# Performance work log

Measured on AMD Instinct MI355X. Metric: run time of the kernel, lower is better.

The kernel has to match this reference:

```python
"""Bidirectional hybrid encoder trunk, 2 interleaved layers.

Layer 0: windowed grouped-query attention (|t-s| <= 128) with ALiBi and a learned
per-head sink logit, computed in banded blocks. Layer 1: LongNet-style dilated
sliding-window attention with three (window, dilation) head groups (128,1),
(512,4), (2048,16), keys gathered by stride (residue classes), group outputs
merged per head slot with softmax-denominator weights. Each layer is followed by
a dense SwiGLU FFN. Pre-RMSNorm, plain residual adds, final RMSNorm.

Input  x: (BATCH, SEQ, D_MODEL) float32
Output  : (BATCH, SEQ, D_MODEL)
"""
import jax, jax.numpy as jnp
from jax import lax

D_MODEL = 1024
BATCH = 16
SEQ = 2048
DEPTH = 2

HEAD_DIM = 64
H_A = D_MODEL // HEAD_DIM
KV_A = 4
G_A = H_A // KV_A
WINDOW_A = 128
BLOCK_A = 128
H_B = D_MODEL // HEAD_DIM
DILATED_GROUPS = ((128, 1), (512, 4), (2048, 16))
N_GROUPS_B = len(DILATED_GROUPS)
BLOCK_B = 64
D_FF = -(-8 * D_MODEL // (3 * 256)) * 256
RMS_EPS = 1e-6
NEG = -1e30


def rmsnorm(x, g):
    x32 = x.astype(jnp.float32)
    y = x32 * lax.rsqrt(jnp.mean(x32 * x32, axis=-1, keepdims=True) + RMS_EPS)
    return (y * g.astype(jnp.float32)).astype(x.dtype)


def alibi_slopes(n):
    return 2.0 ** (-8.0 * jnp.arange(1, n + 1, dtype=jnp.float32) / n)


def banded_attention(q, k, v, slopes, dist_unit, window, block):
    """Bidirectional banded softmax attention with ALiBi.
    q: (N, L, Hk, G, dh); k, v: (N, L, Hk, dh); slopes: (Hk, G).
    Query t attends keys s with |s - t| <= window, logit bias -slope * dist_unit * |s - t|.
    Returns out (N, L, Hk, G, dh) and log softmax denominator (N, L, Hk, G) in float32."""
    n, L, hk, g, dh = q.shape
    c = window // block
    nb = -(-L // block)
    lp = nb * block
    kw = (2 * c + 1) * block
    qb = jnp.pad(q, ((0, 0), (0, lp - L), (0, 0), (0, 0), (0, 0))).reshape(n, nb, block, hk, g, dh)
    pad_k = ((0, 0), (window, window + lp - L), (0, 0), (0, 0))
    kb = jnp.pad(k, pad_k).reshape(n, nb + 2 * c, block, hk, dh)
    vb = jnp.pad(v, pad_k).reshape(n, nb + 2 * c, block, hk, dh)
    kwin = jnp.concatenate([kb[:, j:j + nb] for j in range(2 * c + 1)], axis=2)
    vwin = jnp.concatenate([vb[:, j:j + nb] for j in range(2 * c + 1)], axis=2)
    scores = jnp.einsum('nbqhgd,nbkhd->nbhgqk', qb, kwin,
                        preferred_element_type=jnp.float32) * (dh ** -0.5)
    rel = jnp.arange(kw)[None, :] - window - jnp.arange(block)[:, None]
    key_pos = jnp.arange(nb)[:, None] * block - window + jnp.arange(kw)[None, :]
    valid = (jnp.abs(rel)[None] <= window) & ((key_pos >= 0) & (key_pos < L))[:, None, :]
    dist = jnp.abs(rel).astype(jnp.float32) * dist_unit
    scores = scores - slopes.astype(jnp.float32)[:, :, None, None] * dist
    scores = jnp.where(valid[None, :, None, None], scores, NEG)
    m = jnp.max(scores, axis=-1)
    p = jnp.exp(scores - m[..., None])
    den = jnp.sum(p, axis=-1)
    lse = m + jnp.log(den)
    out = jnp.einsum('nbhgqk,nbkhd->nbqhgd', p.astype(v.dtype), vwin,
                     preferred_element_type=jnp.float32)
    out = out / jnp.moveaxis(den, -1, 2)[..., None]
    out = out.reshape(n, lp, hk, g, dh)[:, :L]
    lse = jnp.moveaxis(lse, -1, 2).reshape(n, lp, hk, g)[:, :L]
    return out.astype(q.dtype), lse


def window_gqa_sink(h, w_qkv, w_out, sink):
    """h: (B, S, D) -> (B, S, D). Windowed GQA, ALiBi, per-head sink logit."""
    b, s, _ = h.shape
    qkv = h @ w_qkv
    q = qkv[..., :H_A * HEAD_DIM].reshape(b, s, KV_A, G_A, HEAD_DIM)
    k = qkv[..., H_A * HEAD_DIM:(H_A + KV_A) * HEAD_DIM].reshape(b, s, KV_A, HEAD_DIM)
    v = qkv[..., (H_A + KV_A) * HEAD_DIM:].reshape(b, s, KV_A, HEAD_DIM)
    slopes = alibi_slopes(H_A).reshape(KV_A, G_A)
    o, lse = banded_attention(q, k, v, slopes, 1, WINDOW_A, BLOCK_A)
    o = o * jax.nn.sigmoid(lse - sink.astype(jnp.float32).reshape(KV_A, G_A))[..., None]
    return o.astype(h.dtype).reshape(b, s, H_A * HEAD_DIM) @ w_out


def to_residue(t, dil):
    b, s, hh, dh = t.shape
    return t.reshape(b, s // dil, dil, hh, dh).transpose(0, 2, 1, 3, 4).reshape(b * dil, s // dil, hh, dh)


def from_residue(t, b, dil):
    rest = t.shape[2:]
    L = t.shape[1]
    t = t.reshape((b, dil, L) + rest)
    t = jnp.swapaxes(t, 1, 2)
    return t.reshape((b, L * dil) + rest)


def dilated_mixture_attention(h, w_qkv, w_out):
    """h: (B, S, D) -> (B, S, D). LongNet dilated attention, bidirectional."""
    b, s, _ = h.shape
    qkv = (h @ w_qkv).reshape(b, s, N_GROUPS_B, 3, H_B, HEAD_DIM)
    slopes = alibi_slopes(H_B)[:, None]
    outs, lses = [], []
    for gi, (win, dil) in enumerate(DILATED_GROUPS):
        q = to_residue(qkv[:, :, gi, 0], dil)[:, :, :, None]
        k = to_residue(qkv[:, :, gi, 1], dil)
        v = to_residue(qkv[:, :, gi, 2], dil)
        o, lse = banded_attention(q, k, v, slopes, dil, win // (2 * dil), BLOCK_B)
        outs.append(from_residue(o[:, :, :, 0], b, dil))
        lses.append(from_residue(lse[:, :, :, 0], b, dil))
    wts = jax.nn.softmax(jnp.stack(lses), axis=0)
    o = jnp.einsum('gbsh,gbshd->bshd', wts, jnp.stack(outs).astype(jnp.float32))
    return o.astype(h.dtype).reshape(b, s, H_B * HEAD_DIM) @ w_out


def swiglu(h, w_gate, w_up, w_down):
    return (jax.nn.silu(h @ w_gate) * (h @ w_up)) @ w_down


def setup_inputs(seed: int = 0) -> dict:
    key = jax.random.key(seed)
    ks = jax.random.split(key, 14)
    n_a = (DEPTH + 1) // 2
    n_b = DEPTH // 2
    qkv_a = (H_A + 2 * KV_A) * HEAD_DIM
    qkv_b = N_GROUPS_B * 3 * H_B * HEAD_DIM
    f32 = jnp.float32

    def w(k, shape, fan_in):
        return jax.random.normal(k, shape, f32) * fan_in ** -0.5

    return {
        "x": jax.random.normal(ks[0], (BATCH, SEQ, D_MODEL), f32),
        "norm_mix": 1.0 + 0.02 * jax.random.normal(ks[1], (DEPTH, D_MODEL), f32),
        "norm_ffn": 1.0 + 0.02 * jax.random.normal(ks[2], (DEPTH, D_MODEL), f32),
        "w_qkv_a": w(ks[3], (n_a, D_MODEL, qkv_a), D_MODEL),
        "w_out_a": w(ks[4], (n_a, H_A * HEAD_DIM, D_MODEL), H_A * HEAD_DIM),
        "sink_a": 0.5 * jax.random.normal(ks[5], (n_a, H_A), f32),
        "w_qkv_b": w(ks[6], (n_b, D_MODEL, qkv_b), D_MODEL),
        "w_out_b": w(ks[7], (n_b, H_B * HEAD_DIM, D_MODEL), H_B * HEAD_DIM),
        "w_gate": w(ks[8], (DEPTH, D_MODEL, D_FF), D_MODEL),
        "w_up": w(ks[9], (DEPTH, D_MODEL, D_FF), D_MODEL),
        "w_down": w(ks[10], (DEPTH, D_FF, D_MODEL), D_FF),
        "norm_final": 1.0 + 0.02 * jax.random.normal(ks[11], (D_MODEL,), f32),
    }


def reference(x, norm_mix, norm_ffn, w_qkv_a, w_out_a, sink_a, w_qkv_b, w_out_b,
              w_gate, w_up, w_down, norm_final):
    for i in range(DEPTH):
        h = rmsnorm(x, norm_mix[i])
        j = i // 2
        if i % 2 == 0:
            x = x + window_gqa_sink(h, w_qkv_a[j], w_out_a[j], sink_a[j])
        else:
            x = x + dilated_mixture_attention(h, w_qkv_b[j], w_out_b[j])
        h = rmsnorm(x, norm_ffn[i])
        x = x + swiglu(h, w_gate[i], w_up[i], w_down[i])
    return rmsnorm(x, norm_final)
```

## Files before the change

### kernel.hip

```cpp
#include <hip/hip_runtime.h>
#include <hip/hip_cooperative_groups.h>
#include <cstdio>
#include <cstdint>
namespace cg = cooperative_groups;
namespace pg8 {
#define PG8_LAS __attribute__((address_space(3)))
typedef unsigned short bf16_t;
typedef short bf16x8 __attribute__((ext_vector_type(8)));
typedef float f32x4 __attribute__((ext_vector_type(4)));
typedef unsigned u32x4 __attribute__((ext_vector_type(4)));
constexpr int BM = 256, BK = 64, HALF = 128, HTB = HALF * BK * 2  , STAGE_BYTES = 8 * HTB, NXCD = 8, WGM = 8;

__host__ __device__ __forceinline__ int lds_byte(int r, int c) { const int st = (r >> 4) * 2 + (c >> 5), rr = r & 15, cc = c & 31, ob = rr * 64 + cc * 2; return st * 1024 + (ob ^ (((ob >> 9) & 1) << 5)); }
__host__ __device__ __forceinline__ void stage_rc(int b, int& R, int& C) { const int st = b / 1024, sb = b % 1024, swz = sb ^ (((sb >> 9) & 1) << 5); R = (st >> 1) * 16 + swz / 64; C = (st & 1) * 32 + (swz % 64) / 2; }
__host__ __device__ __forceinline__ int perm32(int rho) { const int n = rho >> 4, i = rho & 15; return 8 * (i >> 2) + 4 * n + (i & 3); }

struct Unit { int pm, pn; };
struct Gemm { const bf16_t* A; const bf16_t* Bt; int M, N, K; };

struct StaticOrder {
    int nM, nN, nwg, G, c;
    __host__ __device__ void init(int M, int N, int G_, int c_) { nM = M / BM; nN = N / BM; nwg = nM * nN; G = G_; c = c_; }
    __host__ __device__ bool next(int i, Unit& u) const {
        const long L = (long)i * G + c; if (L >= nwg) return false;
        int wgid = (int)L; { const int q = nwg / NXCD, r = nwg % NXCD, xcd = wgid % NXCD, off = wgid / NXCD; wgid = (xcd < r ? xcd * (q + 1) : r * (q + 1) + (xcd - r) * q) + off; }
        const int nig = WGM * nN, gid = wgid / nig, fm = gid * WGM, gsz = (nM - fm) < WGM ? (nM - fm) : WGM;
        u.pm = fm + ((wgid % nig) % gsz); u.pn = (wgid % nig) / gsz; return true;
    }
    __device__ __forceinline__ void a_ready(const Unit&) const {}
    __device__ __forceinline__ void done(const Unit&) const {}
};

__device__ __forceinline__ unsigned cvt_pk_bf16(float lo, float hi) { unsigned r; asm volatile("v_cvt_pk_bf16_f32 %0, %1, %2" : "=v"(r) : "v"(lo), "v"(hi)); return r; }
constexpr float RMS_EPS_F = 1e-6f;
constexpr float QK_C2 = 0.125f * 1.4426950408889634f;
__device__ __forceinline__ float row_rscale(const float* ssqp, int row, int fq) {
    const f32x4 p = *(const f32x4*)(ssqp + (size_t)row * 16 + 4 * fq);
    float s = (p[0] + p[1]) + (p[2] + p[3]);
    s += __shfl_xor(s, 16); s += __shfl_xor(s, 32);
    return rsqrtf(s * (1.0f / 1024.0f) + RMS_EPS_F);
}
struct EpiQKV {
    static constexpr bool PERM = true, AFTER_DRAIN = false;
    bf16_t* O; int ldc; const float* ssqp; int qtiles;
    __device__ __forceinline__ void operator()(const f32x4 (&acc)[2][2][4][2], const Unit& u, int wr, int wc, int fr, int fq) const {
        const int row0 = u.pm * BM + wr * 64 + fr, col0 = u.pn * BM + wc * 32 + 8 * fq;
        const float sc = (u.pn < qtiles) ? QK_C2 : 1.0f;
#pragma unroll
        for (int ai = 0; ai < 2; ++ai)
#pragma unroll
            for (int m = 0; m < 4; ++m) { const int row = row0 + ai * HALF + m * 16; const float r = row_rscale(ssqp, row, fq) * sc;
                bf16_t* rowp = O + (size_t)row * ldc + col0;
#pragma unroll
                for (int bj = 0; bj < 2; ++bj) { const f32x4 v0 = acc[ai][bj][m][0] * r, v1 = acc[ai][bj][m][1] * r;
                    u32x4 w; w.x = cvt_pk_bf16(v0[0], v0[1]); w.y = cvt_pk_bf16(v0[2], v0[3]); w.z = cvt_pk_bf16(v1[0], v1[1]); w.w = cvt_pk_bf16(v1[2], v1[3]);
                    *(u32x4*)(rowp + bj * HALF) = w; } }
    }
};
struct EpiResid {
    static constexpr bool PERM = true, AFTER_DRAIN = false;
    bf16_t* xb; float* ssqp_out;
    __device__ __forceinline__ void operator()(const f32x4 (&acc)[2][2][4][2], const Unit& u, int wr, int wc, int fr, int fq) const {
        const int row0 = u.pm * BM + wr * 64 + fr, col0 = u.pn * BM + wc * 32 + 8 * fq;
#pragma unroll
        for (int ai = 0; ai < 2; ++ai)
#pragma unroll
            for (int m = 0; m < 4; ++m) { const int row = row0 + ai * HALF + m * 16; const size_t off = (size_t)row * 1024 + col0; float ss = 0.f;
#pragma unroll
                for (int bj = 0; bj < 2; ++bj) {
                    const u32x4 b = *(const u32x4*)(xb + off + bj * HALF);
                    f32x4 v0 = acc[ai][bj][m][0], v1 = acc[ai][bj][m][1];
                    v0[0] += __builtin_bit_cast(float, b.x << 16); v0[1] += __builtin_bit_cast(float, b.x & 0xffff0000u); v0[2] += __builtin_bit_cast(float, b.y << 16); v0[3] += __builtin_bit_cast(float, b.y & 0xffff0000u);
                    v1[0] += __builtin_bit_cast(float, b.z << 16); v1[1] += __builtin_bit_cast(float, b.z & 0xffff0000u); v1[2] += __builtin_bit_cast(float, b.w << 16); v1[3] += __builtin_bit_cast(float, b.w & 0xffff0000u);
                    u32x4 w; w.x = cvt_pk_bf16(v0[0], v0[1]); w.y = cvt_pk_bf16(v0[2], v0[3]); w.z = cvt_pk_bf16(v1[0], v1[1]); w.w = cvt_pk_bf16(v1[2], v1[3]);
                    *(u32x4*)(xb + off + bj * HALF) = w;
                    ss += (v0[0] * v0[0] + v0[1] * v0[1]) + (v0[2] * v0[2] + v0[3] * v0[3]) + (v1[0] * v1[0] + v1[1] * v1[1]) + (v1[2] * v1[2] + v1[3] * v1[3]); }
                ss += __shfl_xor(ss, 16); ss += __shfl_xor(ss, 32);
                if (fq == 0) ssqp_out[(size_t)row * 16 + u.pn * 4 + wc] = ss; }
    }
};
struct EpiSwiGLU {
    static constexpr bool PERM = true, AFTER_DRAIN = false;
    bf16_t* H; const float* ssqp;
    __device__ __forceinline__ void operator()(const f32x4 (&acc)[2][2][4][2], const Unit& u, int wr, int wc, int fr, int fq) const {
        const int row0 = u.pm * BM + wr * 64 + fr, hcol = u.pn * HALF + wc * 32 + 8 * fq;
#pragma unroll
        for (int ai = 0; ai < 2; ++ai)
#pragma unroll
            for (int m = 0; m < 4; ++m) { const int row = row0 + ai * HALF + m * 16; const float r = row_rscale(ssqp, row, fq);
                float hv[8];
#pragma unroll
                for (int n = 0; n < 2; ++n)
#pragma unroll
                    for (int j = 0; j < 4; ++j) { const float g = acc[ai][0][m][n][j] * r, up = acc[ai][1][m][n][j] * r;
                        const float sg = g * __builtin_amdgcn_rcpf(1.0f + __builtin_amdgcn_exp2f(-1.4426950408889634f * g)); hv[n * 4 + j] = sg * up; }
                u32x4 w; w.x = cvt_pk_bf16(hv[0], hv[1]); w.y = cvt_pk_bf16(hv[2], hv[3]); w.z = cvt_pk_bf16(hv[4], hv[5]); w.w = cvt_pk_bf16(hv[6], hv[7]);
                *(u32x4*)(H + (size_t)row * 2816 + hcol) = w; }
    }
};

template <class Epi, class Sched, bool ALIGN_EPI = false, bool SP2 = false>
__device__ __forceinline__ void gemm_phase(PG8_LAS unsigned char* lds, const Gemm g, const Sched& S, const Epi& E, const int tid) {
    const int wid = __builtin_amdgcn_readfirstlane(tid >> 6), lane = tid & 63, wr = wid >> 2, wc = wid & 3, fr = lane & 15, fq = lane >> 4;
    const int K = g.K, nt = K / BK;
    unsigned voffA[2], voffB[2];
#pragma unroll
    for (int i = 0; i < 2; ++i) { int R, C; stage_rc(tid * 16 + i * 8192, R, C); const int Rb = Epi::PERM ? ((R & ~31) + perm32(R & 31)) : R;
        voffA[i] = (unsigned)(R * K + C) * 2u; voffB[i] = (unsigned)(Rb * K + C) * 2u; }
    const size_t kstep = (size_t)(BK * 2);
    const size_t hstep = (size_t)HALF * K * 2;
    const size_t tstep = 2 * hstep;
    const unsigned ldsw = (unsigned)wid * 1024u;
    const int aoff = lds_byte(wr * 64 + fr, fq * 8), boff = lds_byte(wc * 32 + fr, fq * 8);
#define PG8_SA(b, h) (((b) * 2 + (h)) * HTB)
#define PG8_SB(b, h) ((4 + (b) * 2 + (h)) * HTB)
#define PG8_STAGE(bufoff, gbase, voff) do { _Pragma("unroll") for (int _i = 0; _i < 2; ++_i) \
        __builtin_amdgcn_global_load_lds((const unsigned*)((const char*)(gbase) + (voff)[_i]), (PG8_LAS unsigned*)(lds + (bufoff) + ldsw + _i * 8192), 16, 0, 0); } while (0)
#define PG8_LDA(dst, b, h) do { _Pragma("unroll") for (int m = 0; m < 4; ++m) _Pragma("unroll") for (int k = 0; k < 2; ++k) dst[m][k] = *(const PG8_LAS bf16x8*)(lds + PG8_SA(b, h) + aoff + m * 2048 + k * 1024); } while (0)
#define PG8_LDB(dst, b, h) do { _Pragma("unroll") for (int n = 0; n < 2; ++n) _Pragma("unroll") for (int k = 0; k < 2; ++k) dst[n][k] = *(const PG8_LAS bf16x8*)(lds + PG8_SB(b, h) + boff + n * 2048 + k * 1024); } while (0)
#define PG8_MMA(ai, bj, At, Bt) do { __builtin_amdgcn_s_setprio(1); _Pragma("unroll") for (int m = 0; m < 4; ++m) _Pragma("unroll") for (int n = 0; n < 2; ++n) _Pragma("unroll") for (int k = 0; k < 2; ++k) \
        acc[ai][bj][m][n] = __builtin_amdgcn_mfma_f32_16x16x32_bf16(Bt[n][k], At[m][k], acc[ai][bj][m][n], 0, 0, 0); __builtin_amdgcn_s_setprio(0); } while (0)
#define PG8_WAIT_V(n) asm volatile("s_waitcnt vmcnt(" #n ")" ::: "memory")
#define PG8_WAIT_L(n) asm volatile("s_waitcnt lgkmcnt(" #n ")" ::: "memory")
#define PG8_BAR __builtin_amdgcn_s_barrier()
#define PG8_SCHED __builtin_amdgcn_sched_barrier(0)
    Unit cur, nxt; int ui = 0;
    if (!S.next(0, cur)) return;
    f32x4 acc[2][2][4][2];
#pragma unroll
    for (int a = 0; a < 2; ++a)
#pragma unroll
        for (int b = 0; b < 2; ++b)
#pragma unroll
            for (int m = 0; m < 4; ++m)
#pragma unroll
                for (int n = 0; n < 2; ++n) acc[a][b][m][n] = (f32x4){0.f, 0.f, 0.f, 0.f};
    bf16x8 At[4][2], B0[2][2], B1[2][2];
    const char* cA = (const char*)g.A + (size_t)cur.pm * tstep; const char* cB = (const char*)g.Bt + (size_t)cur.pn * tstep;
    S.a_ready(cur);
    if constexpr (SP2) {
        PG8_STAGE(PG8_SB(0, 0), cB, voffB); PG8_STAGE(PG8_SB(0, 1), cB + hstep, voffB); PG8_STAGE(PG8_SA(0, 0), cA, voffA); PG8_STAGE(PG8_SA(0, 1), cA + hstep, voffA);
        if (wr == 1) PG8_BAR;
        PG8_WAIT_V(2); PG8_BAR;
        PG8_STAGE(PG8_SB(1, 0), cB + kstep, voffB); PG8_STAGE(PG8_SA(1, 0), cA + kstep, voffA); PG8_STAGE(PG8_SB(1, 1), cB + hstep + kstep, voffB);
        PG8_WAIT_V(6); PG8_BAR;
    } else {
        PG8_STAGE(PG8_SB(0, 0), cB, voffB); PG8_STAGE(PG8_SA(0, 0), cA, voffA); PG8_STAGE(PG8_SB(0, 1), cB + hstep, voffB); PG8_STAGE(PG8_SA(0, 1), cA + hstep, voffA);
        if (wr == 1) PG8_BAR;
        PG8_WAIT_V(4); PG8_BAR;
        PG8_STAGE(PG8_SB(1, 0), cB + kstep, voffB); PG8_STAGE(PG8_SA(1, 0), cA + kstep, voffA); PG8_STAGE(PG8_SB(1, 1), cB + hstep + kstep, voffB);
        PG8_WAIT_V(6); PG8_BAR;
    }
    for (;;) {
        const bool has_next = S.next(ui + 1, nxt);
        const char* nA = has_next ? (const char*)g.A + (size_t)nxt.pm * tstep : cA; const char* nB = has_next ? (const char*)g.Bt + (size_t)nxt.pn * tstep : cB;
        for (int t = 0; t < nt; t += 2) {
            const bool last = (t == nt - 2);
            const char* a1 = cA + (size_t)(t + 1) * kstep;
            const char* a2 = last ? nA : cA + (size_t)(t + 2) * kstep; const char* b2 = last ? nB : cB + (size_t)(t + 2) * kstep;
            const char* a3 = a2 + kstep; const char* b3 = b2 + kstep;
            if (last && has_next) S.a_ready(nxt);
            if constexpr (SP2) {
            PG8_LDB(B0, 0, 0); PG8_LDB(B1, 0, 1); PG8_SCHED; PG8_LDA(At, 0, 0); PG8_STAGE(PG8_SA(1, 1), a1 + hstep, voffA);
            PG8_WAIT_V(8); PG8_WAIT_L(0); PG8_BAR; PG8_MMA(0, 0, At, B0); PG8_MMA(0, 1, At, B1); PG8_BAR; PG8_SCHED;
            PG8_LDA(At, 0, 1); PG8_STAGE(PG8_SB(0, 0), b2, voffB); PG8_STAGE(PG8_SB(0, 1), b2 + hstep, voffB); PG8_STAGE(PG8_SA(0, 0), a2, voffA);
            PG8_WAIT_V(8); PG8_WAIT_L(0); PG8_BAR; PG8_MMA(1, 0, At, B0); PG8_MMA(1, 1, At, B1); PG8_BAR; PG8_SCHED;
            PG8_LDB(B0, 1, 0); PG8_LDB(B1, 1, 1); PG8_SCHED; PG8_LDA(At, 1, 0); PG8_STAGE(PG8_SA(0, 1), a2 + hstep, voffA);
            PG8_WAIT_V(8); PG8_WAIT_L(0); PG8_BAR; PG8_MMA(0, 0, At, B0); PG8_MMA(0, 1, At, B1); PG8_BAR; PG8_SCHED;
            PG8_LDA(At, 1, 1); PG8_STAGE(PG8_SB(1, 0), b3, voffB); PG8_STAGE(PG8_SB(1, 1), b3 + hstep, voffB); PG8_STAGE(PG8_SA(1, 0), a3, voffA);
            PG8_WAIT_V(8); PG8_WAIT_L(0); PG8_BAR; PG8_MMA(1, 0, At, B0); PG8_MMA(1, 1, At, B1); PG8_BAR; PG8_SCHED;
            } else {
            PG8_LDB(B0, 0, 0); PG8_SCHED; PG8_LDA(At, 0, 0); PG8_STAGE(PG8_SA(1, 1), a1 + hstep, voffA);
            PG8_WAIT_L(8); PG8_BAR; PG8_WAIT_L(0); PG8_MMA(0, 0, At, B0); PG8_BAR; PG8_SCHED;
            PG8_LDB(B1, 0, 1); PG8_STAGE(PG8_SB(0, 0), b2, voffB);
            PG8_BAR; PG8_WAIT_L(0); PG8_MMA(0, 1, At, B1); PG8_BAR;
            PG8_LDA(At, 0, 1); PG8_STAGE(PG8_SA(0, 0), a2, voffA);
            PG8_BAR; PG8_WAIT_L(0); PG8_MMA(1, 0, At, B0); PG8_BAR; PG8_SCHED;
            PG8_STAGE(PG8_SB(0, 1), b2 + hstep, voffB);
            PG8_WAIT_V(6); PG8_BAR; PG8_MMA(1, 1, At, B1); PG8_BAR;
            PG8_LDB(B0, 1, 0); PG8_SCHED; PG8_LDA(At, 1, 0); PG8_STAGE(PG8_SA(0, 1), a2 + hstep, voffA);
            PG8_WAIT_L(8); PG8_BAR; PG8_WAIT_L(0); PG8_MMA(0, 0, At, B0); PG8_BAR; PG8_SCHED;
            PG8_LDB(B1, 1, 1); PG8_STAGE(PG8_SB(1, 0), b3, voffB);
            PG8_BAR; PG8_WAIT_L(0); PG8_MMA(0, 1, At, B1); PG8_BAR;
            PG8_LDA(At, 1, 1); PG8_STAGE(PG8_SA(1, 0), a3, voffA);
            PG8_BAR; PG8_WAIT_L(0); PG8_MMA(1, 0, At, B0); PG8_BAR; PG8_SCHED;
            PG8_STAGE(PG8_SB(1, 1), b3 + hstep, voffB);
            PG8_WAIT_V(6); PG8_BAR; PG8_MMA(1, 1, At, B1); PG8_BAR;
            }
        }
        if constexpr (ALIGN_EPI) { if (wr == 0) PG8_BAR; }
        if constexpr (!Epi::AFTER_DRAIN) { E(acc, cur, wr, wc, fr, fq); S.done(cur); }
        if (!has_next) break;
#pragma unroll
        for (int a = 0; a < 2; ++a)
#pragma unroll
            for (int b = 0; b < 2; ++b)
#pragma unroll
                for (int m = 0; m < 4; ++m)
#pragma unroll
                    for (int n = 0; n < 2; ++n) acc[a][b][m][n] = (f32x4){0.f, 0.f, 0.f, 0.f};
        cur = nxt; cA = nA; cB = nB; ++ui;
        if constexpr (ALIGN_EPI) { if (wr == 1) PG8_BAR; }
    }
    PG8_WAIT_V(0);
    if constexpr (!ALIGN_EPI) { if (wr == 0) PG8_BAR; }
    PG8_BAR;
    if constexpr (Epi::AFTER_DRAIN) { E.fused(acc, cur, wr, wc, fr, fq, lds, wid, lane); S.done(cur); }
#undef PG8_SA
#undef PG8_SB
#undef PG8_STAGE
#undef PG8_LDA
#undef PG8_LDB
#undef PG8_MMA
#undef PG8_WAIT_V
#undef PG8_WAIT_L
#undef PG8_BAR
#undef PG8_SCHED
}
}
namespace att {
#define ATT_LAS __attribute__((address_space(3)))
typedef unsigned short bf16_t;
typedef short bf16x8 __attribute__((ext_vector_type(8)));
typedef short s16x4 __attribute__((ext_vector_type(4)));
typedef short v4i16_t __attribute__((ext_vector_type(4)));
typedef float f32x16 __attribute__((ext_vector_type(16)));
typedef float f32x4 __attribute__((ext_vector_type(4)));
typedef unsigned u32x4 __attribute__((ext_vector_type(4)));
typedef float f32x2_t __attribute__((ext_vector_type(2)));
typedef __bf16 bf16x2_t __attribute__((ext_vector_type(2)));
constexpr float NEGF = -1e30f, LOG2E = 1.4426950408889634f;
constexpr int TILE_B = 16384;
constexpr int WSF_OFF = 131072;

__device__ __forceinline__ int crow(int r, int hi) { return (r & 3) + 8 * (r >> 2) + 4 * hi; }
__device__ __forceinline__ unsigned cvtpk(float lo, float hi) { f32x2_t v = {lo, hi}; bf16x2_t b = __builtin_convertvector(v, bf16x2_t); return __builtin_bit_cast(unsigned, b); }
__device__ __forceinline__ s16x4 vtr(const ATT_LAS char* p) { return __builtin_bit_cast(s16x4, __builtin_amdgcn_ds_read_tr16_b64_v4i16((ATT_LAS v4i16_t*)p)); }
__device__ __forceinline__ float bf2f(unsigned short b) { return __builtin_bit_cast(float, (unsigned)b << 16); }

__device__ __forceinline__ void stage_write(ATT_LAS char* tile, int idx, u32x4 kv, u32x4 vv) {
    const int key = idx >> 3, ch = idx & 7;
    *(ATT_LAS u32x4*)(tile + ch * 1024 + key * 16) = kv;
    *(ATT_LAS u32x4*)(tile + 8192 + (ch >> 2) * 4096 + (key >> 4) * 1024 + (key & 15) * 64 + (ch & 3) * 16) = vv;
}

struct WS { f32x16 o0, o1; float m, l; };

__device__ __forceinline__ void tile_step(WS& s, const ATT_LAS char* tile, const bf16x8 (&qr)[4], float fd0, float slope2, float Wf, ATT_LAS float* wsf, int lane) {
    const int r32 = lane & 31, hi = lane >> 5;
    const ATT_LAS char* kb = tile + hi * 1024 + r32 * 16;
    f32x16 p0, p1;
#pragma unroll
    for (int r = 0; r < 16; ++r) { p0[r] = 0.f; p1[r] = 0.f; }
#pragma unroll
    for (int d0 = 0; d0 < 4; ++d0) {
        const bf16x8 b0 = *(const ATT_LAS bf16x8*)(kb + d0 * 2048), b1 = *(const ATT_LAS bf16x8*)(kb + d0 * 2048 + 512);
        p0 = __builtin_amdgcn_mfma_f32_32x32x16_bf16(b0, qr[d0], p0, 0, 0, 0);
        p1 = __builtin_amdgcn_mfma_f32_32x32x16_bf16(b1, qr[d0], p1, 0, 0, 0);
    }
    float mx = NEGF;
#pragma unroll
    for (int r = 0; r < 16; ++r) {
        const float c = (float)((r & 3) + 8 * (r >> 2));
        const float a0 = __builtin_fabsf(fd0 + c), a1 = __builtin_fabsf(fd0 + (c + 32.f));
        const float x0 = __builtin_fmaf(-slope2, a0, p0[r]), x1 = __builtin_fmaf(-slope2, a1, p1[r]);
        p0[r] = (a0 <= Wf) ? x0 : NEGF; p1[r] = (a1 <= Wf) ? x1 : NEGF;
        mx = __builtin_fmaxf(mx, __builtin_fmaxf(p0[r], p1[r]));
    }
    mx = __builtin_fmaxf(mx, __shfl_xor(mx, 32));
    const float mn = __builtin_fmaxf(s.m, mx);
    const float f = __builtin_amdgcn_exp2f(s.m - mn);
    s.m = mn;
    float ls = 0.f;
#pragma unroll
    for (int r = 0; r < 16; ++r) { p0[r] = __builtin_amdgcn_exp2f(p0[r] - mn); p1[r] = __builtin_amdgcn_exp2f(p1[r] - mn); ls += p0[r] + p1[r]; }
    s.l = s.l * f + ls;
    if (__any(f != 1.0f)) {
        if (hi == 0) wsf[r32] = f;
#pragma unroll
        for (int i = 0; i < 4; ++i) { const f32x4 fv = *(const ATT_LAS f32x4*)(wsf + 8 * i + 4 * hi);
#pragma unroll
            for (int j = 0; j < 4; ++j) { s.o0[4 * i + j] *= fv[j]; s.o1[4 * i + j] *= fv[j]; } }
    }
    u32x4 pw[4];
#pragma unroll
    for (int j = 0; j < 4; ++j) { pw[0][j] = cvtpk(p0[2 * j], p0[2 * j + 1]); pw[1][j] = cvtpk(p0[8 + 2 * j], p0[9 + 2 * j]); pw[2][j] = cvtpk(p1[2 * j], p1[2 * j + 1]); pw[3][j] = cvtpk(p1[8 + 2 * j], p1[9 + 2 * j]); }
    const ATT_LAS char* vb = tile + 8192 + ((lane >> 4) & 1) * 32 + (lane & 3) * 8 + (4 * hi + ((lane & 15) >> 2)) * 64;
#pragma unroll
    for (int ks = 0; ks < 4; ++ks) {
        const s16x4 l0 = vtr(vb + ks * 1024), h0 = vtr(vb + ks * 1024 + 512), l1 = vtr(vb + 4096 + ks * 1024), h1 = vtr(vb + 4096 + ks * 1024 + 512);
        const bf16x8 v0 = (bf16x8){l0[0], l0[1], l0[2], l0[3], h0[0], h0[1], h0[2], h0[3]}, v1 = (bf16x8){l1[0], l1[1], l1[2], l1[3], h1[0], h1[1], h1[2], h1[3]};
        const bf16x8 pa = __builtin_bit_cast(bf16x8, pw[ks]);
        s.o0 = __builtin_amdgcn_mfma_f32_32x32x16_bf16(pa, v0, s.o0, 0, 0, 0);
        s.o1 = __builtin_amdgcn_mfma_f32_32x32x16_bf16(pa, v1, s.o1, 0, 0, 0);
    }
}

__device__ __forceinline__ void store_o(const WS& s, float inv, bf16_t* orow0, size_t rstride, ATT_LAS float* wsf, int lane) {
    const int r32 = lane & 31, hi = lane >> 5;
    if (hi == 0) wsf[r32] = inv;
#pragma unroll
    for (int i = 0; i < 4; ++i) { const f32x4 fv = *(const ATT_LAS f32x4*)(wsf + 8 * i + 4 * hi);
#pragma unroll
        for (int j = 0; j < 4; ++j) { const int r = 4 * i + j; bf16_t* p = orow0 + (size_t)crow(r, hi) * rstride + r32;
            p[0] = (bf16_t)(cvtpk(s.o0[r] * fv[j], 0.f) & 0xffffu); p[32] = (bf16_t)(cvtpk(s.o1[r] * fv[j], 0.f) & 0xffffu); } }
}

__device__ __forceinline__ void attn_a_item(int item, const bf16_t* qkv  , bf16_t* O  , const float* sink, ATT_LAS char* lds, const int tid) {
    const int lane = tid & 63, wave = __builtin_amdgcn_readfirstlane(tid >> 6), r32 = lane & 31, hi = lane >> 5;
    const int qb = item & 31, kvh = (item >> 5) & 3, b = item >> 7;
    const int q0 = qb * 64, tok0 = b * 2048;
    ATT_LAS float* wsf = (ATT_LAS float*)(lds + WSF_OFF) + wave * 64;
    {
        u32x4 kr[5], vr[5];
#pragma unroll
        for (int j = 0; j < 5; ++j) { const int ks = q0 - 128 + 64 * j;
            if (ks >= 0 && ks < 2048) { const bf16_t* src = qkv + (size_t)(tok0 + ks + (tid >> 3)) * 1536 + 1024 + kvh * 64 + (tid & 7) * 8; kr[j] = *(const u32x4*)src; vr[j] = *(const u32x4*)(src + 256); } }
#pragma unroll
        for (int j = 0; j < 5; ++j) { const int ks = q0 - 128 + 64 * j; if (ks >= 0 && ks < 2048) stage_write(lds + j * TILE_B, tid, kr[j], vr[j]); }
    }
    const int g = wave & 3, half = wave >> 2, hq = kvh * 4 + g, qpos = q0 + 32 * half + r32;
    bf16x8 qr[4];
#pragma unroll
    for (int d0 = 0; d0 < 4; ++d0) qr[d0] = *(const bf16x8*)(qkv + (size_t)(tok0 + qpos) * 1536 + hq * 64 + d0 * 16 + hi * 8);
    const float slope2 = __builtin_amdgcn_exp2f(-0.5f * (float)(hq + 1)) * LOG2E;
    __syncthreads();
    WS s;
#pragma unroll
    for (int r = 0; r < 16; ++r) { s.o0[r] = 0.f; s.o1[r] = 0.f; }
    s.m = NEGF; s.l = 0.f;
    for (int j = 0; j < 5; ++j) { const int ks = q0 - 128 + 64 * j;
        if (ks >= 0 && ks < 2048) tile_step(s, lds + j * TILE_B, qr, (float)(ks - qpos + 4 * hi), slope2, 128.f, wsf, lane); }
    const float lt = s.l + __shfl_xor(s.l, 32);
    const float inv = 1.0f / (lt + __builtin_amdgcn_exp2f(sink[hq] * LOG2E - s.m));
    store_o(s, inv, O + (size_t)(tok0 + q0 + 32 * half) * 1024 + hq * 64, 1024, wsf, lane);
    __syncthreads();
}

__device__ __forceinline__ void attn_b_item(int item, int gi, int dil, const bf16_t* qkv  , bf16_t* O  , float* lse  , ATT_LAS char* lds, const int tid) {
    const int lane = tid & 63, wave = __builtin_amdgcn_readfirstlane(tid >> 6), r32 = lane & 31, hi = lane >> 5;
    const int hp = item & 7, within = (item >> 3) & 15, b = item >> 7;
    const int res = within % dil, qb = within / dil, L = 2048 / dil, u0 = qb * 128, tokb = b * 2048 + res;
    ATT_LAS float* wsf = (ATT_LAS float*)(lds + WSF_OFF) + wave * 64;
    {
        u32x4 kr[8], vr[8];
#pragma unroll
        for (int t = 0; t < 8; ++t) { const int j = t & 3, hh = t >> 2, ks = u0 - 64 + 64 * j;
            if (ks >= 0 && ks < L) { const bf16_t* src = qkv + (size_t)(tokb + (ks + (tid >> 3)) * dil) * 3072 + 1024 + (2 * hp + hh) * 64 + (tid & 7) * 8; kr[t] = *(const u32x4*)src; vr[t] = *(const u32x4*)(src + 1024); } }
#pragma unroll
        for (int t = 0; t < 8; ++t) { const int j = t & 3, ks = u0 - 64 + 64 * j; if (ks >= 0 && ks < L) stage_write(lds + t * TILE_B, tid, kr[t], vr[t]); }
    }
    const int hh = wave >> 2, wq = wave & 3, h = 2 * hp + hh, qpos = u0 + 32 * wq + r32;
    const size_t qtok = (size_t)(tokb + qpos * dil);
    bf16x8 qr[4];
#pragma unroll
    for (int d0 = 0; d0 < 4; ++d0) qr[d0] = *(const bf16x8*)(qkv + qtok * 3072 + h * 64 + d0 * 16 + hi * 8);
    const float slope2 = __builtin_amdgcn_exp2f(-0.5f * (float)(h + 1)) * LOG2E * (float)dil;
    bf16_t* orow0 = O + (size_t)(tokb + (u0 + 32 * wq) * dil) * 1024 + h * 64;
    const size_t rstride = (size_t)dil * 1024;
    WS s;
    if (gi == 0) {
#pragma unroll
        for (int r = 0; r < 16; ++r) { s.o0[r] = 0.f; s.o1[r] = 0.f; }
        s.m = NEGF; s.l = 0.f;
    } else {
        s.m = lse[qtok * 16 + h]; s.l = (hi == 0) ? 1.0f : 0.0f;
#pragma unroll
        for (int r = 0; r < 16; ++r) { const bf16_t* p = orow0 + (size_t)crow(r, hi) * rstride + r32; s.o0[r] = bf2f(p[0]); s.o1[r] = bf2f(p[32]); }
    }
    __syncthreads();
    for (int jj = 0; jj < 3; ++jj) { const int j = (wq >> 1) + jj, ks = u0 - 64 + 64 * j;
        if (ks >= 0 && ks < L) tile_step(s, lds + (hh * 4 + j) * TILE_B, qr, (float)(ks - qpos + 4 * hi), slope2, 64.f, wsf, lane); }
    const float lt = s.l + __shfl_xor(s.l, 32);
    if (hi == 0) lse[qtok * 16 + h] = s.m + __builtin_log2f(lt);
    store_o(s, 1.0f / lt, orow0, rstride, wsf, lane);
    __syncthreads();
}
}

#ifndef MK_MULTI
#define MK_MULTI 0
#endif
#ifndef REP_PH
#define REP_PH -1
#endif
#define LAS __attribute__((address_space(3)))
typedef unsigned short bf16;
typedef unsigned v4u __attribute__((ext_vector_type(4)));
typedef float f32x4 __attribute__((ext_vector_type(4)));
constexpr int NWAVES = 8, T = 16 * 2048, D = 1024, FF = 2816, NPH = 16;
constexpr size_t MiB = 1u << 20;
constexpr size_t WS_SSQ = 0, WS_LSE = 2 * MiB;
constexpr size_t WS_WQKVA = 4 * MiB, WS_WOA = 7 * MiB, WS_WGU0 = 9 * MiB, WS_WD0 = 20 * MiB, WS_WQKVB = 26 * MiB, WS_WOB = 44 * MiB, WS_WGU1 = 46 * MiB, WS_WD1 = 57 * MiB;
constexpr size_t WS_CTL = 63 * MiB, CTL_BYTES = 16384;
constexpr int MISC_OFF = 133120;
constexpr size_t WS_XB = 64 * MiB, WS_O = 128 * MiB, WS_BIG = 192 * MiB, WS_END = 384 * MiB;
constexpr int LDS_BYTES = 147456;

__device__ __forceinline__ unsigned f2bf(float f) { unsigned u = __builtin_bit_cast(unsigned, f); return (u + 0x7fffu + ((u >> 16) & 1u)) >> 16; }
__device__ __forceinline__ unsigned pk2(float lo, float hi) { return f2bf(lo) | (f2bf(hi) << 16); }
__device__ __forceinline__ float wave_sum(float v) {
#pragma unroll
    for (int o = 1; o < 64; o <<= 1) v += __shfl_xor(v, o);
    return v;
}
#define XB_TMO      128
#define XB_XCNT(j)  (256  + 64 * (j))
#define XB_XSUB(j)  (1280 + 64 * (j))
#define XB_XGEN(j)  (2304 + 64 * (j))
#define XB_TOP      3328
#define XB_TOPGEN   3392
#define XCD_BAR_WORDS 3456
#define XB_SPIN_CAP (1u << 18)

__device__ __forceinline__ unsigned xb_ld(unsigned* p)              { return __hip_atomic_load(p, __ATOMIC_RELAXED, __HIP_MEMORY_SCOPE_AGENT); }
__device__ __forceinline__ unsigned xb_add(unsigned* p, unsigned v) { return __hip_atomic_fetch_add(p, v, __ATOMIC_RELAXED, __HIP_MEMORY_SCOPE_AGENT); }
__device__ __forceinline__ unsigned xb_xcc_id() { return (unsigned)__builtin_amdgcn_s_getreg((3 << 11) | 20) & 0xFu; }
#define XB_SPIN(cond, bar) do { unsigned _sp = 0; while (cond) { __builtin_amdgcn_s_sleep(1); \
    if ((++_sp & 255u) == 0u) { if (xb_ld(&(bar)[XB_TMO])) break; if (_sp > XB_SPIN_CAP) { atomicAdd(&(bar)[XB_TMO], 1u); break; } } } } while (0)

struct XcdBarrier {
    unsigned* bar; unsigned x;
    volatile LAS unsigned* st;
};

__device__ __forceinline__ XcdBarrier xcd_barrier_post(unsigned* bar, volatile LAS unsigned* st) {
    XcdBarrier b; b.bar = bar; b.x = xb_xcc_id(); b.st = st;
    if (threadIdx.x == 0) (void)xb_add(&bar[XB_XCNT(b.x)], 1u);
    return b;
}
__device__ __forceinline__ void xcd_barrier_complete(unsigned* bar, unsigned x, unsigned& nloc, unsigned& nx) {
    const unsigned G = gridDim.x * gridDim.y * gridDim.z;
    unsigned sum, cnt, mine, sp = 0u;
    for (;;) {
        sum = 0u; cnt = 0u; mine = 0u;
#pragma unroll
        for (unsigned j = 0; j < 16; ++j) { const unsigned c = xb_ld(&bar[XB_XCNT(j)]); sum += c; cnt += (c > 0u) ? 1u : 0u; mine = (j == x) ? c : mine; }
        if (sum == G) break;
        __builtin_amdgcn_s_sleep(1);
        if ((++sp & 255u) == 0u) { if (xb_ld(&bar[XB_TMO])) break; if (sp > XB_SPIN_CAP) { atomicAdd(&bar[XB_TMO], 1u); break; } }
    }
    nloc = mine > 0u ? mine : 1u; nx = cnt > 0u ? cnt : 1u;
}

__device__ __forceinline__ void xcd_barrier(const XcdBarrier& b) {
    asm volatile("s_waitcnt vmcnt(0)" ::: "memory");
    __syncthreads();
    if (threadIdx.x == 0) {
        unsigned* bar = b.bar;
        __builtin_amdgcn_s_waitcnt(0);
        unsigned nloc = b.st[0], nx = b.st[1];
        if (nloc == 0u) { xcd_barrier_complete(bar, b.x, nloc, nx); b.st[0] = nloc; b.st[1] = nx; }
        const unsigned old = xb_add(&bar[XB_XSUB(b.x)], 1u);
        const unsigned gen = old / nloc;
        if (old + 1u == (gen + 1u) * nloc) {
            __builtin_amdgcn_fence(__ATOMIC_RELEASE, "agent");
            asm volatile("s_waitcnt vmcnt(0)" ::: "memory");
            const unsigned og = xb_add(&bar[XB_TOP], 1u);
            const unsigned tg = og / nx;
            if (og + 1u == (tg + 1u) * nx) xb_add(&bar[XB_TOPGEN], 1u);
            else XB_SPIN(xb_ld(&bar[XB_TOPGEN]) == tg, bar);
            __builtin_amdgcn_fence(__ATOMIC_ACQUIRE, "agent");
            xb_add(&bar[XB_XGEN(b.x)], 1u);
            asm volatile("s_waitcnt vmcnt(0)" ::: "memory");
        } else {
            XB_SPIN(xb_ld(&bar[XB_XGEN(b.x)]) == gen, bar);
            __builtin_amdgcn_fence(__ATOMIC_ACQUIRE, "agent");
            asm volatile("s_waitcnt vmcnt(0)" ::: "memory");
        }
    }
    __syncthreads();
}

__device__ __forceinline__ void transpose_item(const float* W, int K, int N, bf16* WT, const float* gs, int mode, LAS float* scr, int item, int lane) {
    const int nblk = N / 32, kb = item / nblk, nb = item % nblk, k0 = 64 * kb, n0 = 32 * nb;
#pragma unroll 8
    for (int i = 0; i < 32; ++i) { const int kk = 2 * i + (lane >> 5); const float sc = gs ? gs[k0 + kk] : 1.0f; scr[kk * 33 + (lane & 31)] = W[(size_t)(k0 + kk) * N + n0 + (lane & 31)] * sc; }
    asm volatile("s_waitcnt lgkmcnt(0)" ::: "memory");
    const int c = lane & 7;
    const int rbase = (mode == 0) ? n0 : (256 * (n0 >> 7) + (n0 & 127) + (mode == 2 ? 128 : 0));
#pragma unroll
    for (int j = 0; j < 4; ++j) { const int n = (lane >> 3) + 8 * j; const LAS float* s = scr + (8 * c) * 33 + n;
        v4u o; o.x = pk2(s[0 * 33], s[1 * 33]); o.y = pk2(s[2 * 33], s[3 * 33]); o.z = pk2(s[4 * 33], s[5 * 33]); o.w = pk2(s[6 * 33], s[7 * 33]);
        *(v4u*)(WT + (size_t)(rbase + n) * K + k0 + 8 * c) = o; }
    asm volatile("s_waitcnt lgkmcnt(0)" ::: "memory");
}

struct Args { const float* in[12]; float* out; unsigned char* ws; int ph_lo, ph_hi; };

__global__ void __launch_bounds__(NWAVES * 64, 2) fwd_megakernel(Args a) {
    extern __shared__ __attribute__((aligned(16))) unsigned char lds_raw[];
    LAS unsigned char* lds = (LAS unsigned char*)lds_raw;
    cg::grid_group grid = cg::this_grid();
    const int G = gridDim.x, bid = blockIdx.x;
    unsigned char* ws = a.ws;
    float* ssqp = (float*)(ws + WS_SSQ); float* lse = (float*)(ws + WS_LSE);
    bf16* XB = (bf16*)(ws + WS_XB); bf16* OB = (bf16*)(ws + WS_O); bf16* BIG = (bf16*)(ws + WS_BIG);
    const int NGW = G * NWAVES;
    if (threadIdx.x < 2) ((volatile LAS unsigned*)(lds + MISC_OFF))[threadIdx.x] = 0u;
    __syncthreads();
    XcdBarrier bar = xcd_barrier_post((unsigned*)(ws + WS_CTL), (volatile LAS unsigned*)(lds + MISC_OFF));

    bool rep_done = false;
    for (int ph = a.ph_lo; ph < a.ph_hi; ++ph) {
        int tid = threadIdx.x; asm volatile("" : "+v"(tid));
        const int lane = tid & 63, wave = __builtin_amdgcn_readfirstlane(tid >> 6), gw = bid * NWAVES + wave;
        if (ph == 0) {
            LAS float* scr = (LAS float*)(lds + wave * 16384);
            constexpr int I_QA = 16 * 48, I_O = 16 * 32, I_G = 16 * 88, I_D = 44 * 32, I_QB = 16 * 288;
            constexpr int NITEMS = I_QA + 2 * I_O + 4 * I_G + 2 * I_D + I_QB;
            for (int it = gw; it < NITEMS; it += NGW) {
                int r = it;
                if (r < I_QA) { transpose_item(a.in[3], D, 1536, (bf16*)(ws + WS_WQKVA), a.in[1], 0, scr, r, lane); continue; } r -= I_QA;
                if (r < I_O) { transpose_item(a.in[4], D, D, (bf16*)(ws + WS_WOA), nullptr, 0, scr, r, lane); continue; } r -= I_O;
                if (r < I_O) { transpose_item(a.in[7], D, D, (bf16*)(ws + WS_WOB), nullptr, 0, scr, r, lane); continue; } r -= I_O;
                if (r < I_G) { transpose_item(a.in[8], D, FF, (bf16*)(ws + WS_WGU0), a.in[2], 1, scr, r, lane); continue; } r -= I_G;
                if (r < I_G) { transpose_item(a.in[9], D, FF, (bf16*)(ws + WS_WGU0), a.in[2], 2, scr, r, lane); continue; } r -= I_G;
                if (r < I_G) { transpose_item(a.in[8] + (size_t)D * FF, D, FF, (bf16*)(ws + WS_WGU1), a.in[2] + D, 1, scr, r, lane); continue; } r -= I_G;
                if (r < I_G) { transpose_item(a.in[9] + (size_t)D * FF, D, FF, (bf16*)(ws + WS_WGU1), a.in[2] + D, 2, scr, r, lane); continue; } r -= I_G;
                if (r < I_D) { transpose_item(a.in[10], FF, D, (bf16*)(ws + WS_WD0), nullptr, 0, scr, r, lane); continue; } r -= I_D;
                if (r < I_D) { transpose_item(a.in[10] + (size_t)FF * D, FF, D, (bf16*)(ws + WS_WD1), nullptr, 0, scr, r, lane); continue; } r -= I_D;
                transpose_item(a.in[6], D, 9216, (bf16*)(ws + WS_WQKVB), a.in[1] + D, 0, scr, r, lane);
            }
            for (int m = gw; m < T; m += NGW) {
                const f32x4* xr = (const f32x4*)(a.in[0] + (size_t)m * D) + lane;
                f32x4 v[4]; float s = 0.f;
#pragma unroll
                for (int j = 0; j < 4; ++j) { v[j] = xr[64 * j]; s += (v[j].x * v[j].x + v[j].y * v[j].y) + (v[j].z * v[j].z + v[j].w * v[j].w); }
                s = wave_sum(s);
                unsigned long long* o8 = (unsigned long long*)(XB + (size_t)m * D) + lane;
#pragma unroll
                for (int j = 0; j < 4; ++j) o8[64 * j] = (unsigned long long)pk2(v[j].x, v[j].y) | ((unsigned long long)pk2(v[j].z, v[j].w) << 32);
                if (lane < 16) ssqp[(size_t)m * 16 + lane] = (lane == 0) ? s : 0.f;
            }
            __syncthreads();
        } else if (ph == 1 || ph == 6 || ph == 8 || ph == 10) {
            const int gi = (ph - 6) >> 1;
            const int N = (ph == 1) ? 1536 : 3072;
            const bf16* Bt = (ph == 1) ? (const bf16*)(ws + WS_WQKVA) : (const bf16*)(ws + WS_WQKVB) + (size_t)gi * 3072 * D;
            pg8::Gemm g{XB, Bt, T, N, D}; pg8::StaticOrder S; S.init(T, N, G, bid);
            pg8::EpiQKV E{BIG, N, ssqp, 4};
#ifndef DIS_QKV
            pg8::gemm_phase<pg8::EpiQKV, pg8::StaticOrder, true, true>(lds, g, S, E, tid);
#endif
        } else if (ph == 2) {
#ifndef DIS_ATTA
            for (int it = bid; it < 2048; it += G) att::attn_a_item(it, BIG, OB, a.in[5], (LAS char*)lds, tid);
#endif
        } else if (ph == 7 || ph == 9 || ph == 11) {
            const int gi = (ph - 7) >> 1, dil = (gi == 0) ? 1 : (gi == 1 ? 4 : 16);
#ifndef DIS_ATTB
            for (int it = bid; it < 2048; it += G) att::attn_b_item(it, gi, dil, BIG, OB, lse, (LAS char*)lds, tid);
#endif
        } else if (ph == 3 || ph == 5 || ph == 12 || ph == 14) {
            const bool down = (ph == 5 || ph == 14);
            const bf16* A = down ? BIG : OB;
            const bf16* Bt = (const bf16*)(ws + (ph == 3 ? WS_WOA : ph == 5 ? WS_WD0 : ph == 12 ? WS_WOB : WS_WD1));
            pg8::Gemm g{A, Bt, T, D, down ? FF : D}; pg8::StaticOrder S; S.init(T, D, G, bid);
            pg8::EpiResid E{XB, ssqp};
#ifndef DIS_RES
            pg8::gemm_phase<pg8::EpiResid, pg8::StaticOrder, true, true>(lds, g, S, E, tid);
#endif
        } else if (ph == 4 || ph == 13) {
            const bf16* Bt = (const bf16*)(ws + (ph == 4 ? WS_WGU0 : WS_WGU1));
            pg8::Gemm g{XB, Bt, T, 2 * FF, D}; pg8::StaticOrder S; S.init(T, 2 * FF, G, bid);
            pg8::EpiSwiGLU E{BIG, ssqp};
#ifndef DIS_SWI
            pg8::gemm_phase<pg8::EpiSwiGLU, pg8::StaticOrder, true, true>(lds, g, S, E, tid);
#endif
        } else {
            const float* gf = a.in[11];
            for (int m = gw; m < T; m += NGW) {
                float s = (lane < 16) ? ssqp[(size_t)m * 16 + lane] : 0.f;
                s = wave_sum(s);
                const float r = rsqrtf(s * (1.0f / 1024.0f) + 1e-6f);
                const unsigned long long* xr = (const unsigned long long*)(XB + (size_t)m * D) + lane;
                f32x4* orow = (f32x4*)(a.out + (size_t)m * D) + lane;
#pragma unroll
                for (int j = 0; j < 4; ++j) { const f32x4 gv = ((const f32x4*)gf)[lane + 64 * j]; const unsigned long long w = xr[64 * j]; const unsigned lo = (unsigned)w, hi = (unsigned)(w >> 32);
                    f32x4 v; v.x = __builtin_bit_cast(float, lo << 16); v.y = __builtin_bit_cast(float, lo & 0xffff0000u); v.z = __builtin_bit_cast(float, hi << 16); v.w = __builtin_bit_cast(float, hi & 0xffff0000u);
                    orow[64 * j] = v * r * gv; }
            }
        }
        if (ph + 1 < a.ph_hi) {
            if (ph == 0) { __threadfence(); grid.sync(); __builtin_amdgcn_fence(__ATOMIC_ACQUIRE, "agent"); }
            else xcd_barrier(bar);
        }
        if (REP_PH >= 0 && ph == REP_PH && !rep_done) { rep_done = true; --ph; }
    }
}

extern "C" void kernel_launch(void* const* d_in, const int* in_sizes, int n_in, void* d_out, int out_size, void* d_ws, size_t ws_size, hipStream_t stream) {
    static int grid = 0;
    if (grid == 0) {
        int dev = 0, cus = 0, per_cu = 0;
        if (n_in != 12 || out_size != T * D || ws_size < WS_END) { fprintf(stderr, "kernel_launch: unexpected shapes (n_in %d out %d ws %zu)\n", n_in, out_size, ws_size); grid = -1; return; }
        hipGetDevice(&dev);
        hipDeviceGetAttribute(&cus, hipDeviceAttributeMultiprocessorCount, dev);
        if (hipFuncSetAttribute((const void*)fwd_megakernel, hipFuncAttributeMaxDynamicSharedMemorySize, LDS_BYTES) != hipSuccess) { fprintf(stderr, "kernel_launch: hipFuncSetAttribute failed\n"); grid = -1; return; }
        if (hipOccupancyMaxActiveBlocksPerMultiprocessor(&per_cu, (const void*)fwd_megakernel, NWAVES * 64, LDS_BYTES) != hipSuccess || per_cu < 1) { fprintf(stderr, "kernel_launch: occupancy query says %d\n", per_cu); per_cu = 1; }
        (void)hipGetLastError();
        grid = cus;
        fprintf(stderr, "kernel_launch: grid %d (per_cu %d)\n", grid, per_cu);
    }
    if (grid < 0) return;
    if (hipMemsetAsync((char*)d_ws + WS_CTL, 0, CTL_BYTES, stream) != hipSuccess) { fprintf(stderr, "kernel_launch: memset failed\n"); return; }
    Args a{};
    for (int i = 0; i < 12; ++i) a.in[i] = (const float*)d_in[i];
    a.out = (float*)d_out; a.ws = (unsigned char*)d_ws;
#if MK_MULTI
    for (int ph = 0; ph < NPH; ++ph) {
        a.ph_lo = ph; a.ph_hi = ph + 1;
        void* args[] = {&a};
        hipError_t e = hipLaunchCooperativeKernel((const void*)fwd_megakernel, dim3(grid), dim3(NWAVES * 64), args, LDS_BYTES, stream);
        if (e != hipSuccess) { fprintf(stderr, "launch %d failed: %s\n", ph, hipGetErrorString(e)); break; }
    }
#else
    a.ph_lo = 0; a.ph_hi = NPH;
    void* args[] = {&a};
    hipError_t e = hipLaunchCooperativeKernel((const void*)fwd_megakernel, dim3(grid), dim3(NWAVES * 64), args, LDS_BYTES, stream);
    if (e != hipSuccess) fprintf(stderr, "cooperative launch failed: %s (grid %d)\n", hipGetErrorString(e), grid);
#endif
}
```

Before: 2.493 ms.

## Split dilated attention into independent half-workgroups with LDS skew and batched prologue loads

Dilated attention work items are split so each half of the workgroup (4 waves) handles one head independently. Each half synchronizes through an LDS-counter spin barrier, which replaces the full-workgroup __syncthreads and is meant to cut barrier stalls between heads. The K tile layout in LDS is rotated per channel to avoid bank conflicts on the MFMA operand reads. The weight transpose and input-conversion prologues are restructured to issue all global loads before use, for more memory-level parallelism. The inter-phase barrier condition is also changed, and the spin barrier and first-iteration __syncthreads pairing add correctness risk.

```diff
diff --git a/kernel.hip b/kernel.hip
--- a/kernel.hip
+++ b/kernel.hip
@@ -229,6 +229,7 @@
 typedef unsigned u32x4 __attribute__((ext_vector_type(4)));
 typedef float f32x2_t __attribute__((ext_vector_type(2)));
 typedef __bf16 bf16x2_t __attribute__((ext_vector_type(2)));
+typedef ATT_LAS unsigned ATT_LAS_U; typedef ATT_LAS char ATT_LAS_C; typedef ATT_LAS float ATT_LAS_F;
 constexpr float NEGF = -1e30f, LOG2E = 1.4426950408889634f;
 constexpr int TILE_B = 16384;
 constexpr int WSF_OFF = 131072;
@@ -240,7 +241,7 @@
 
 __device__ __forceinline__ void stage_write(ATT_LAS char* tile, int idx, u32x4 kv, u32x4 vv) {
     const int key = idx >> 3, ch = idx & 7;
-    *(ATT_LAS u32x4*)(tile + ch * 1024 + key * 16) = kv;
+    *(ATT_LAS u32x4*)(tile + ch * 1024 + ((key + ch) & 63) * 16) = kv;
     *(ATT_LAS u32x4*)(tile + 8192 + (ch >> 2) * 4096 + (key >> 4) * 1024 + (key & 15) * 64 + (ch & 3) * 16) = vv;
 }
 
@@ -248,13 +249,13 @@
 
 __device__ __forceinline__ void tile_step(WS& s, const ATT_LAS char* tile, const bf16x8 (&qr)[4], float fd0, float slope2, float Wf, ATT_LAS float* wsf, int lane) {
     const int r32 = lane & 31, hi = lane >> 5;
-    const ATT_LAS char* kb = tile + hi * 1024 + r32 * 16;
     f32x16 p0, p1;
 #pragma unroll
     for (int r = 0; r < 16; ++r) { p0[r] = 0.f; p1[r] = 0.f; }
 #pragma unroll
     for (int d0 = 0; d0 < 4; ++d0) {
-        const bf16x8 b0 = *(const ATT_LAS bf16x8*)(kb + d0 * 2048), b1 = *(const ATT_LAS bf16x8*)(kb + d0 * 2048 + 512);
+        const int ch = 2 * d0 + hi; const ATT_LAS char* kc = tile + ch * 1024;
+        const bf16x8 b0 = *(const ATT_LAS bf16x8*)(kc + ((r32 + ch) & 63) * 16), b1 = *(const ATT_LAS bf16x8*)(kc + ((r32 + 32 + ch) & 63) * 16);
         p0 = __builtin_amdgcn_mfma_f32_32x32x16_bf16(b0, qr[d0], p0, 0, 0, 0);
         p1 = __builtin_amdgcn_mfma_f32_32x32x16_bf16(b1, qr[d0], p1, 0, 0, 0);
     }
@@ -337,20 +338,27 @@
     __syncthreads();
 }
 
-__device__ __forceinline__ void attn_b_item(int item, int gi, int dil, const bf16_t* qkv  , bf16_t* O  , float* lse  , ATT_LAS char* lds, const int tid) {
-    const int lane = tid & 63, wave = __builtin_amdgcn_readfirstlane(tid >> 6), r32 = lane & 31, hi = lane >> 5;
-    const int hp = item & 7, within = (item >> 3) & 15, b = item >> 7;
+__device__ __forceinline__ void half_barrier(ATT_LAS unsigned* cnt, unsigned& gen) {
+    __builtin_amdgcn_fence(__ATOMIC_RELEASE, "workgroup");
+    if ((threadIdx.x & 63) == 0) __hip_atomic_fetch_add(cnt, 1u, __ATOMIC_RELAXED, __HIP_MEMORY_SCOPE_WORKGROUP);
+    gen += 4u;
+    while (__hip_atomic_load(cnt, __ATOMIC_RELAXED, __HIP_MEMORY_SCOPE_WORKGROUP) < gen) __builtin_amdgcn_s_sleep(1);
+    __builtin_amdgcn_fence(__ATOMIC_ACQUIRE, "workgroup");
+}
+__device__ __forceinline__ void attn_b_half(int item, int gi, int dil, const bf16_t* qkv  , bf16_t* O  , float* lse  ,
+                                            ATT_LAS char* ldsh, ATT_LAS float* wsf, const int t256, const int wq, const int lane, ATT_LAS unsigned* cnt, unsigned& gen, const bool wg_sync_after_stage) {
+    const int r32 = lane & 31, hi = lane >> 5;
+    const int h = item & 15, within = (item >> 4) & 15, b = item >> 8;
     const int res = within % dil, qb = within / dil, L = 2048 / dil, u0 = qb * 128, tokb = b * 2048 + res;
-    ATT_LAS float* wsf = (ATT_LAS float*)(lds + WSF_OFF) + wave * 64;
     {
         u32x4 kr[8], vr[8];
 #pragma unroll
-        for (int t = 0; t < 8; ++t) { const int j = t & 3, hh = t >> 2, ks = u0 - 64 + 64 * j;
-            if (ks >= 0 && ks < L) { const bf16_t* src = qkv + (size_t)(tokb + (ks + (tid >> 3)) * dil) * 3072 + 1024 + (2 * hp + hh) * 64 + (tid & 7) * 8; kr[t] = *(const u32x4*)src; vr[t] = *(const u32x4*)(src + 1024); } }
-#pragma unroll
-        for (int t = 0; t < 8; ++t) { const int j = t & 3, ks = u0 - 64 + 64 * j; if (ks >= 0 && ks < L) stage_write(lds + t * TILE_B, tid, kr[t], vr[t]); }
-    }
-    const int hh = wave >> 2, wq = wave & 3, h = 2 * hp + hh, qpos = u0 + 32 * wq + r32;
+        for (int t = 0; t < 8; ++t) { const int j = t >> 1, pidx = t256 + 256 * (t & 1), ks = u0 - 64 + 64 * j;
+            if (ks >= 0 && ks < L) { const bf16_t* src = qkv + (size_t)(tokb + (ks + (pidx >> 3)) * dil) * 3072 + 1024 + h * 64 + (pidx & 7) * 8; kr[t] = *(const u32x4*)src; vr[t] = *(const u32x4*)(src + 1024); } }
+#pragma unroll
+        for (int t = 0; t < 8; ++t) { const int j = t >> 1, pidx = t256 + 256 * (t & 1), ks = u0 - 64 + 64 * j; if (ks >= 0 && ks < L) stage_write(ldsh + j * TILE_B, pidx, kr[t], vr[t]); }
+    }
+    const int qpos = u0 + 32 * wq + r32;
     const size_t qtok = (size_t)(tokb + qpos * dil);
     bf16x8 qr[4];
 #pragma unroll
@@ -368,13 +376,14 @@
 #pragma unroll
         for (int r = 0; r < 16; ++r) { const bf16_t* p = orow0 + (size_t)crow(r, hi) * rstride + r32; s.o0[r] = bf2f(p[0]); s.o1[r] = bf2f(p[32]); }
     }
-    __syncthreads();
+    if (wg_sync_after_stage) __syncthreads();
+    half_barrier(cnt, gen);
     for (int jj = 0; jj < 3; ++jj) { const int j = (wq >> 1) + jj, ks = u0 - 64 + 64 * j;
-        if (ks >= 0 && ks < L) tile_step(s, lds + (hh * 4 + j) * TILE_B, qr, (float)(ks - qpos + 4 * hi), slope2, 64.f, wsf, lane); }
+        if (ks >= 0 && ks < L) tile_step(s, ldsh + j * TILE_B, qr, (float)(ks - qpos + 4 * hi), slope2, 64.f, wsf, lane); }
     const float lt = s.l + __shfl_xor(s.l, 32);
     if (hi == 0) lse[qtok * 16 + h] = s.m + __builtin_log2f(lt);
     store_o(s, 1.0f / lt, orow0, rstride, wsf, lane);
-    __syncthreads();
+    half_barrier(cnt, gen);
 }
 }
 
@@ -474,8 +483,15 @@
 
 __device__ __forceinline__ void transpose_item(const float* W, int K, int N, bf16* WT, const float* gs, int mode, LAS float* scr, int item, int lane) {
     const int nblk = N / 32, kb = item / nblk, nb = item % nblk, k0 = 64 * kb, n0 = 32 * nb;
-#pragma unroll 8
-    for (int i = 0; i < 32; ++i) { const int kk = 2 * i + (lane >> 5); const float sc = gs ? gs[k0 + kk] : 1.0f; scr[kk * 33 + (lane & 31)] = W[(size_t)(k0 + kk) * N + n0 + (lane & 31)] * sc; }
+    float wv[32];
+#pragma unroll
+    for (int i = 0; i < 32; ++i) { const int kk = 2 * i + (lane >> 5); wv[i] = W[(size_t)(k0 + kk) * N + n0 + (lane & 31)]; }
+    if (gs) {
+#pragma unroll
+        for (int i = 0; i < 32; ++i) wv[i] *= gs[k0 + 2 * i + (lane >> 5)];
+    }
+#pragma unroll
+    for (int i = 0; i < 32; ++i) scr[(2 * i + (lane >> 5)) * 33 + (lane & 31)] = wv[i];
     asm volatile("s_waitcnt lgkmcnt(0)" ::: "memory");
     const int c = lane & 7;
     const int rbase = (mode == 0) ? n0 : (256 * (n0 >> 7) + (n0 & 127) + (mode == 2 ? 128 : 0));
@@ -522,16 +538,21 @@
                 if (r < I_D) { transpose_item(a.in[10] + (size_t)FF * D, FF, D, (bf16*)(ws + WS_WD1), nullptr, 0, scr, r, lane); continue; } r -= I_D;
                 transpose_item(a.in[6], D, 9216, (bf16*)(ws + WS_WQKVB), a.in[1] + D, 0, scr, r, lane);
             }
-            for (int m = gw; m < T; m += NGW) {
-                const f32x4* xr = (const f32x4*)(a.in[0] + (size_t)m * D) + lane;
-                f32x4 v[4]; float s = 0.f;
-#pragma unroll
-                for (int j = 0; j < 4; ++j) { v[j] = xr[64 * j]; s += (v[j].x * v[j].x + v[j].y * v[j].y) + (v[j].z * v[j].z + v[j].w * v[j].w); }
-                s = wave_sum(s);
-                unsigned long long* o8 = (unsigned long long*)(XB + (size_t)m * D) + lane;
-#pragma unroll
-                for (int j = 0; j < 4; ++j) o8[64 * j] = (unsigned long long)pk2(v[j].x, v[j].y) | ((unsigned long long)pk2(v[j].z, v[j].w) << 32);
-                if (lane < 16) ssqp[(size_t)m * 16 + lane] = (lane == 0) ? s : 0.f;
+            for (int m0 = gw * 4; m0 < T; m0 += NGW * 4) {
+                f32x4 v[4][4];
+#pragma unroll
+                for (int q = 0; q < 4; ++q) { const f32x4* xr = (const f32x4*)(a.in[0] + (size_t)(m0 + q) * D) + lane;
+#pragma unroll
+                    for (int j = 0; j < 4; ++j) v[q][j] = xr[64 * j]; }
+#pragma unroll
+                for (int q = 0; q < 4; ++q) { float s = 0.f;
+#pragma unroll
+                    for (int j = 0; j < 4; ++j) s += (v[q][j].x * v[q][j].x + v[q][j].y * v[q][j].y) + (v[q][j].z * v[q][j].z + v[q][j].w * v[q][j].w);
+                    s = wave_sum(s);
+                    unsigned long long* o8 = (unsigned long long*)(XB + (size_t)(m0 + q) * D) + lane;
+#pragma unroll
+                    for (int j = 0; j < 4; ++j) o8[64 * j] = (unsigned long long)pk2(v[q][j].x, v[q][j].y) | ((unsigned long long)pk2(v[q][j].z, v[q][j].w) << 32);
+                    if (lane < 16) ssqp[(size_t)(m0 + q) * 16 + lane] = (lane == 0) ? s : 0.f; }
             }
             __syncthreads();
         } else if (ph == 1 || ph == 6 || ph == 8 || ph == 10) {
@@ -549,9 +570,18 @@
 #endif
         } else if (ph == 7 || ph == 9 || ph == 11) {
             const int gi = (ph - 7) >> 1, dil = (gi == 0) ? 1 : (gi == 1 ? 4 : 16);
-#ifndef DIS_ATTB
-            for (int it = bid; it < 2048; it += G) att::attn_b_item(it, gi, dil, BIG, OB, lse, (LAS char*)lds, tid);
-#endif
+            {
+                const int hh = wave >> 2, halfid = bid * 2 + hh, nhalf = G * 2;
+                att::ATT_LAS_U* cnt = (att::ATT_LAS_U*)(lds + MISC_OFF + 64) + hh * 16;
+                if (tid < 32) ((att::ATT_LAS_U*)(lds + MISC_OFF + 64))[tid] = 0u;
+                __syncthreads();
+                unsigned gen = 0u;
+                att::ATT_LAS_C* ldsh = (att::ATT_LAS_C*)lds + hh * 65536;
+                att::ATT_LAS_F* wsf = (att::ATT_LAS_F*)(lds + att::WSF_OFF) + wave * 64;
+                if (hh == 1) __syncthreads();
+                bool first = (hh == 0);
+                for (int it = halfid; it < 4096; it += nhalf) { att::attn_b_half(it, gi, dil, BIG, OB, lse, ldsh, wsf, tid & 255, wave & 3, lane, cnt, gen, first); first = false; }
+            }
         } else if (ph == 3 || ph == 5 || ph == 12 || ph == 14) {
             const bool down = (ph == 5 || ph == 14);
             const bf16* A = down ? BIG : OB;
@@ -583,7 +613,7 @@
             }
         }
         if (ph + 1 < a.ph_hi) {
-            if (ph == 0) { __threadfence(); grid.sync(); __builtin_amdgcn_fence(__ATOMIC_ACQUIRE, "agent"); }
+            if (a.ph_hi > NPH) { __threadfence(); grid.sync(); __builtin_amdgcn_fence(__ATOMIC_ACQUIRE, "agent"); }
             else xcd_barrier(bar);
         }
         if (REP_PH >= 0 && ph == REP_PH && !rep_done) { rep_done = true; --ph; }
```

Result: faster. 2.336 ms (-6.3%).
